# Kernel optimization log

Measured on AMD Instinct MI355X. Metric: run time of the kernel, lower is better.

The kernel has to match this reference:

```python
import math
import jax
import jax.numpy as jnp
from jax import lax

D_MODEL = 1024
BATCH = 16
SEQ = 4096
DEPTH = 1

GRID_W = 64
CTX_LEN = 256
NORM_EPS = 1e-6

POOL_WINDOWS = (2, 4, 8, 16)
N_POOL_GROUPS = 4
POOL_WIDTH = D_MODEL
POOL_GROUP = POOL_WIDTH // N_POOL_GROUPS

SSD_EXPAND = 2
D_INNER = SSD_EXPAND * D_MODEL
HEAD_DIM = 64
N_HEADS = D_INNER // HEAD_DIM
D_STATE = 128
N_BC_GROUPS = 4
CONV_K = 4
CONV_LEFT = CONV_K // 2
CHUNK = 128
N_DIR = 2
SSD_NORM_GROUPS = N_BC_GROUPS
CONV_DIM = D_INNER + 2 * N_BC_GROUPS * D_STATE

N_BRANCH = 2
OFF_POOL_V = 0
OFF_POOL_Z = OFF_POOL_V + POOL_WIDTH
OFF_SSD_Z = OFF_POOL_Z + POOL_WIDTH
OFF_GATE = OFF_SSD_Z + D_INNER
OFF_XBC = OFF_GATE + N_BRANCH * D_MODEL
OFF_DT = OFF_XBC + CONV_DIM
IN_COLS = OFF_DT + N_DIR * N_HEADS


def rmsnorm(x, w):
    xf = x.astype(jnp.float32)
    y = xf * lax.rsqrt(jnp.mean(xf * xf, axis=-1, keepdims=True) + NORM_EPS)
    return (y * w.astype(jnp.float32)).astype(x.dtype)


def adaln(cond, w_ada, b_ada):
    mod = jax.nn.silu(cond) @ w_ada + b_ada
    return jnp.split(mod, 3, axis=-1)


def centred_dwconv(u, w, b):
    l = u.shape[1]
    up = jnp.pad(u, ((0, 0), (CONV_LEFT, CONV_K - 1 - CONV_LEFT), (0, 0)))
    out = up[:, 0:l] * w[0]
    for k in range(1, CONV_K):
        out = out + up[:, k:k + l] * w[k]
    return out + b


def box_mean(v, k, axis):
    n = v.shape[axis]
    lo, hi = k // 2, k - 1 - k // 2
    cs = jnp.cumsum(v.astype(jnp.float32), axis=axis)
    pad = [(0, 0)] * v.ndim
    pad[axis] = (1, 0)
    cs = jnp.pad(cs, pad)
    t = jnp.arange(n)
    i_hi = jnp.minimum(t + hi + 1, n)
    i_lo = jnp.maximum(t - lo, 0)
    s = jnp.take(cs, i_hi, axis=axis) - jnp.take(cs, i_lo, axis=axis)
    shape = [1] * v.ndim
    shape[axis] = n
    cnt = (i_hi - i_lo).astype(jnp.float32).reshape(shape)
    return (s / cnt).astype(v.dtype)


def pool_mixer(v, pool_w, pool_scale, rows):
    b, l, _ = v.shape
    diffs = []
    for gi, k in enumerate(POOL_WINDOWS):
        vg = v[..., gi * POOL_GROUP:(gi + 1) * POOL_GROUP]
        if rows is None:
            m = box_mean(vg, k, 1)
        else:
            vg2 = vg.reshape(b, rows, GRID_W, POOL_GROUP)
            m = box_mean(box_mean(vg2, k, 1), k, 2).reshape(b, l, POOL_GROUP)
        diffs.append(m - vg)
    d = jnp.stack(diffs, axis=2)
    y = jnp.einsum('blgi,gio->blgo', d, pool_w).reshape(b, l, POOL_WIDTH)
    return y * pool_scale


def ssd_prep(xbc_raw, dt_raw, conv_w, conv_b, dt_bias, a_log):
    b, l, _ = xbc_raw.shape
    xbc = jax.nn.silu(centred_dwconv(xbc_raw, conv_w, conv_b))
    bc = N_BC_GROUPS * D_STATE
    xs = xbc[..., :D_INNER].reshape(b, l, N_HEADS, HEAD_DIM)
    Bm = xbc[..., D_INNER:D_INNER + bc].reshape(b, l, N_BC_GROUPS, D_STATE)
    Cm = xbc[..., D_INNER + bc:].reshape(b, l, N_BC_GROUPS, D_STATE)
    dt = jax.nn.softplus((dt_raw.reshape(b, l, N_DIR, N_HEADS) + dt_bias).astype(jnp.float32))
    A = -jnp.exp(a_log.astype(jnp.float32))
    return xs, Bm, Cm, dt, A


def ssd_scan(xs, dt, A, Bm, Cm, h0, with_output):
    b, l, h, p = xs.shape
    g, n = Bm.shape[2], Bm.shape[3]
    r = h // g
    nc = l // CHUNK
    a_cs = jnp.cumsum((dt * A).reshape(b, nc, CHUNK, g, r), axis=2)
    xdt = (xs * dt[..., None].astype(xs.dtype)).reshape(b, nc, CHUNK, g, r, p)
    Br = Bm.reshape(b, nc, CHUNK, g, n)
    a_last = a_cs[:, :, -1]
    to_end = jnp.exp(a_last[:, :, None] - a_cs).astype(xs.dtype)
    states = jnp.einsum('bcjgn,bcjgrp->bcgrpn', Br, xdt * to_end[..., None])
    chunk_decay = jnp.exp(a_last).astype(xs.dtype)
    if h0 is None:
        h0 = jnp.zeros((b, h, p, n), xs.dtype)

    def step(carry, inp):
        s, d = inp
        nxt = d[..., None, None] * carry + s
        return nxt, (carry if with_output else None)

    h_final, h_start = lax.scan(step, h0.reshape(b, g, r, p, n),
                                (jnp.moveaxis(states, 1, 0), jnp.moveaxis(chunk_decay, 1, 0)))
    h_final = h_final.reshape(b, h, p, n)
    if not with_output:
        return None, h_final
    h_start = jnp.moveaxis(h_start, 0, 1)
    Cr = Cm.reshape(b, nc, CHUNK, g, n)
    seg = a_cs[:, :, :, None] - a_cs[:, :, None]
    lower = jnp.tril(jnp.ones((CHUNK, CHUNK), dtype=bool))[:, :, None, None]
    L = jnp.exp(jnp.where(lower, seg, -jnp.inf)).astype(xs.dtype)
    cb = jnp.einsum('bcign,bcjgn->bcijg', Cr, Br)
    y_diag = jnp.einsum('bcijgr,bcjgrp->bcigrp', cb[..., None] * L, xdt)
    y_off = jnp.einsum('bcign,bcgrpn->bcigrp', Cr, h_start) * jnp.exp(a_cs).astype(xs.dtype)[..., None]
    return (y_diag + y_off).reshape(b, l, h, p), h_final


def bidir_ssd(xs, dt, A, Bm, Cm, h0_f, h0_b, with_output):
    fl = lambda t: jnp.flip(t, axis=1)
    y_f, st_f = ssd_scan(xs, dt[:, :, 0], A[0], Bm, Cm, h0_f, with_output)
    y_b, st_b = ssd_scan(fl(xs), fl(dt[:, :, 1]), A[1], fl(Bm), fl(Cm), h0_b, with_output)
    y = (y_f + fl(y_b)) if with_output else None
    return y, st_f, st_b


def gated_group_rmsnorm(y, z, w):
    b, l, d = y.shape
    u = (y * jax.nn.silu(z)).astype(jnp.float32).reshape(b, l, SSD_NORM_GROUPS, d // SSD_NORM_GROUPS)
    u = u * lax.rsqrt(jnp.mean(u * u, axis=-1, keepdims=True) + NORM_EPS)
    return (u.reshape(b, l, d) * w.astype(jnp.float32)).astype(y.dtype)


def mixer(h, w_in, b_merge, pool_w, pool_scale, conv_w, conv_b, dt_bias, a_log, d_skip, ssd_norm,
          w_proj_pool, w_proj_ssd, w_out, h0_f, h0_b, rows):
    b, l, _ = h.shape
    proj = h @ w_in
    v = proj[..., OFF_POOL_V:OFF_POOL_Z]
    z_pool = proj[..., OFF_POOL_Z:OFF_SSD_Z]
    z_ssd = proj[..., OFF_SSD_Z:OFF_GATE]
    gates = jax.nn.sigmoid(proj[..., OFF_GATE:OFF_XBC] + b_merge)
    xbc_raw = proj[..., OFF_XBC:OFF_DT]
    dt_raw = proj[..., OFF_DT:]
    y_pool = pool_mixer(v, pool_w, pool_scale, rows) * jax.nn.silu(z_pool)
    xs, Bm, Cm, dt, A = ssd_prep(xbc_raw, dt_raw, conv_w, conv_b, dt_bias, a_log)
    y_ssd, st_f, st_b = bidir_ssd(xs, dt, A, Bm, Cm, h0_f, h0_b, True)
    y_ssd = (y_ssd + d_skip[:, None] * xs).reshape(b, l, D_INNER)
    y_ssd = gated_group_rmsnorm(y_ssd, z_ssd, ssd_norm)
    merged = gates[..., :D_MODEL] * (y_pool @ w_proj_pool) + gates[..., D_MODEL:] * (y_ssd @ w_proj_ssd)
    return merged @ w_out, st_f, st_b


def context_states(hc, w_in, conv_w, conv_b, dt_bias, a_log):
    proj = hc @ w_in[:, OFF_XBC:]
    xs, Bm, Cm, dt, A = ssd_prep(proj[..., :CONV_DIM], proj[..., CONV_DIM:], conv_w, conv_b, dt_bias, a_log)
    _, st_f, st_b = bidir_ssd(xs, dt, A, Bm, Cm, None, None, False)
    return st_f, st_b


def _normal(key, shape, scale):
    return jax.random.normal(key, shape, jnp.float32) * scale


def setup_inputs(seed: int = 0) -> dict:
    key = jax.random.key(seed)
    ks = jax.random.split(key, 24)
    D = D_MODEL
    dt0 = jnp.exp(jax.random.uniform(ks[12], (DEPTH, N_DIR, N_HEADS), jnp.float32,
                                     minval=math.log(1e-3), maxval=math.log(1e-1)))
    return {
        'x': _normal(ks[0], (BATCH, SEQ, D), 1.0),
        'c': _normal(ks[1], (BATCH, D), 1.0),
        'ctx': _normal(ks[2], (BATCH, CTX_LEN, D), 1.0),
        'c_ctx': _normal(ks[3], (D,), 1.0),
        'w_ada': _normal(ks[4], (DEPTH, D, 3 * D), 0.5 * D ** -0.5),
        'b_ada': _normal(ks[5], (DEPTH, 3 * D), 0.02),
        'norm_pre': 1.0 + _normal(ks[6], (DEPTH, D), 0.05),
        'norm_post': 1.0 + _normal(ks[7], (DEPTH, D), 0.05),
        'w_in': _normal(ks[8], (DEPTH, D, IN_COLS), D ** -0.5),
        'b_merge': _normal(ks[9], (DEPTH, N_BRANCH * D), 0.02),
        'pool_w': _normal(ks[10], (DEPTH, N_POOL_GROUPS, POOL_GROUP, POOL_GROUP), POOL_GROUP ** -0.5),
        'pool_scale': 1.0 + _normal(ks[11], (DEPTH, POOL_WIDTH), 0.05),
        'conv_w': _normal(ks[13], (DEPTH, CONV_K, CONV_DIM), CONV_K ** -0.5),
        'conv_b': _normal(ks[14], (DEPTH, CONV_DIM), 0.02),
        'dt_bias': dt0 + jnp.log(-jnp.expm1(-dt0)),
        'a_log': jnp.log(jax.random.uniform(ks[15], (DEPTH, N_DIR, N_HEADS), jnp.float32, minval=1.0, maxval=16.0)),
        'd_skip': 1.0 + _normal(ks[16], (DEPTH, N_HEADS), 0.05),
        'ssd_norm': 1.0 + _normal(ks[17], (DEPTH, D_INNER), 0.05),
        'w_proj_pool': _normal(ks[18], (DEPTH, POOL_WIDTH, D), POOL_WIDTH ** -0.5),
        'w_proj_ssd': _normal(ks[19], (DEPTH, D_INNER, D), D_INNER ** -0.5),
        'w_out': _normal(ks[20], (DEPTH, D, D), D ** -0.5),
    }


def reference(x, c, ctx, c_ctx, w_ada, b_ada, norm_pre, norm_post, w_in, b_merge, pool_w, pool_scale,
              conv_w, conv_b, dt_bias, a_log, d_skip, ssd_norm, w_proj_pool, w_proj_ssd, w_out):
    rows = x.shape[1] // GRID_W
    for layer in range(DEPTH):
        shift, scale, gate = adaln(c[:, None, :], w_ada[layer], b_ada[layer])
        shift_c, scale_c, gate_c = adaln(c_ctx, w_ada[layer], b_ada[layer])
        hc = rmsnorm(ctx, norm_pre[layer]) * (1.0 + scale_c) + shift_c
        if layer + 1 < DEPTH:
            out_c, st_f, st_b = mixer(hc, w_in[layer], b_merge[layer], pool_w[layer], pool_scale[layer],
                                      conv_w[layer], conv_b[layer], dt_bias[layer], a_log[layer],
                                      d_skip[layer], ssd_norm[layer], w_proj_pool[layer],
                                      w_proj_ssd[layer], w_out[layer], None, None, None)
            ctx_next = ctx + gate_c * rmsnorm(out_c, norm_post[layer])
        else:
            st_f, st_b = context_states(hc, w_in[layer], conv_w[layer], conv_b[layer],
                                        dt_bias[layer], a_log[layer])
            ctx_next = ctx
        hx = rmsnorm(x, norm_pre[layer]) * (1.0 + scale) + shift
        out_x, _, _ = mixer(hx, w_in[layer], b_merge[layer], pool_w[layer], pool_scale[layer],
                            conv_w[layer], conv_b[layer], dt_bias[layer], a_log[layer],
                            d_skip[layer], ssd_norm[layer], w_proj_pool[layer],
                            w_proj_ssd[layer], w_out[layer], st_f, st_b, rows)
        x = x + gate * rmsnorm(out_x, norm_post[layer])
        ctx = ctx_next
    return x
```

## Files before the change

### kernel.hip

```cpp
#include <hip/hip_runtime.h>
#include <hip/hip_cooperative_groups.h>
#include <cstdio>
#include <cstdint>
namespace cg = cooperative_groups;
namespace pg8 {
#define PG8_LAS __attribute__((address_space(3)))
typedef unsigned short bf16_t;
typedef short bf16x8 __attribute__((ext_vector_type(8)));
typedef float f32x4 __attribute__((ext_vector_type(4)));
typedef unsigned u32x4 __attribute__((ext_vector_type(4)));
constexpr int BM = 256, BK = 64, HALF = 128, HTB = HALF * BK * 2  , STAGE_BYTES = 8 * HTB, NXCD = 8, WGM = 8;

__host__ __device__ __forceinline__ int lds_byte(int r, int c) { const int st = (r >> 4) * 2 + (c >> 5), rr = r & 15, cc = c & 31, ob = rr * 64 + cc * 2; return st * 1024 + (ob ^ (((ob >> 9) & 1) << 5)); }
__host__ __device__ __forceinline__ void stage_rc(int b, int& R, int& C) { const int st = b / 1024, sb = b % 1024, swz = sb ^ (((sb >> 9) & 1) << 5); R = (st >> 1) * 16 + swz / 64; C = (st & 1) * 32 + (swz % 64) / 2; }
__host__ __device__ __forceinline__ int perm32(int rho) { const int n = rho >> 4, i = rho & 15; return 8 * (i >> 2) + 4 * n + (i & 3); }

struct Unit { int pm, pn; };
struct Gemm { const bf16_t* A; const bf16_t* Bt; int lda, ldb, K, a_pn_off; };
struct StaticOrder {
    int nM, nN, nwg, G, c;
    __host__ __device__ void init(int M, int N, int G_, int c_) { nM = M / BM; nN = N / BM; nwg = nM * nN; G = G_; c = c_; }
    __host__ __device__ bool next(int i, Unit& u) const {
        const long L = (long)i * G + c; if (L >= nwg) return false;
        int wgid = (int)L; { const int q = nwg / NXCD, r = nwg % NXCD, xcd = wgid % NXCD, off = wgid / NXCD; wgid = (xcd < r ? xcd * (q + 1) : r * (q + 1) + (xcd - r) * q) + off; }
        const int nig = WGM * nN, gid = wgid / nig, fm = gid * WGM, gsz = (nM - fm) < WGM ? (nM - fm) : WGM;
        u.pm = fm + ((wgid % nig) % gsz); u.pn = (wgid % nig) / gsz; return true;
    }
    __device__ __forceinline__ void a_ready(const Unit&) const {}
    __device__ __forceinline__ void done(const Unit&) const {}
};
__device__ __forceinline__ unsigned cvt_pk_bf16(float lo, float hi) { unsigned r; asm volatile("v_cvt_pk_bf16_f32 %0, %1, %2" : "=v"(r) : "v"(lo), "v"(hi)); return r; }
template <class Epi, class Sched, bool ALIGN_EPI = false, bool SP2 = false>
__device__ __forceinline__ void gemm_phase(PG8_LAS unsigned char* lds, const Gemm g, const Sched& S, const Epi& E, int tid_in) {
    int tid_l = tid_in; asm volatile("" : "+v"(tid_l));
    const int tid = tid_l, wid = __builtin_amdgcn_readfirstlane(tid >> 6), lane = tid & 63, wr = wid >> 2, wc = wid & 3, fr = lane & 15, fq = lane >> 4;
    const int K = g.K, nt = K / BK;
    unsigned voffA[2], voffB[2];
#pragma unroll
    for (int i = 0; i < 2; ++i) { int R, C; stage_rc(tid * 16 + i * 8192, R, C); const int Rb = Epi::PERM ? ((R & ~31) + perm32(R & 31)) : R;
        voffA[i] = (unsigned)(R * g.lda + C) * 2u; voffB[i] = (unsigned)(Rb * g.ldb + C) * 2u; }
    const size_t kstep = (size_t)(BK * 2);
    const size_t hstepA = (size_t)HALF * g.lda * 2, hstepB = (size_t)HALF * g.ldb * 2;
    const size_t tstepA = 2 * hstepA, tstepB = 2 * hstepB, pnoffA = (size_t)g.a_pn_off * 2;
    const unsigned ldsw = (unsigned)wid * 1024u;
    const int aoff = lds_byte(wr * 64 + fr, fq * 8), boff = lds_byte(wc * 32 + fr, fq * 8);
#define PG8_SA(b, h) (((b) * 2 + (h)) * HTB)
#define PG8_SB(b, h) ((4 + (b) * 2 + (h)) * HTB)
#define PG8_STAGE(bufoff, gbase, voff) do { _Pragma("unroll") for (int _i = 0; _i < 2; ++_i) \
        __builtin_amdgcn_global_load_lds((const unsigned*)((const char*)(gbase) + (voff)[_i]), (PG8_LAS unsigned*)(lds + (bufoff) + ldsw + _i * 8192), 16, 0, 0); } while (0)
#define PG8_LDA(dst, b, h) do { _Pragma("unroll") for (int m = 0; m < 4; ++m) _Pragma("unroll") for (int k = 0; k < 2; ++k) dst[m][k] = *(const PG8_LAS bf16x8*)(lds + PG8_SA(b, h) + aoff + m * 2048 + k * 1024); } while (0)
#define PG8_LDB(dst, b, h) do { _Pragma("unroll") for (int n = 0; n < 2; ++n) _Pragma("unroll") for (int k = 0; k < 2; ++k) dst[n][k] = *(const PG8_LAS bf16x8*)(lds + PG8_SB(b, h) + boff + n * 2048 + k * 1024); } while (0)
#define PG8_MMA(ai, bj, At, Bt) do { __builtin_amdgcn_s_setprio(1); _Pragma("unroll") for (int m = 0; m < 4; ++m) _Pragma("unroll") for (int n = 0; n < 2; ++n) _Pragma("unroll") for (int k = 0; k < 2; ++k) \
        acc[ai][bj][m][n] = __builtin_amdgcn_mfma_f32_16x16x32_bf16(Bt[n][k], At[m][k], acc[ai][bj][m][n], 0, 0, 0); __builtin_amdgcn_s_setprio(0); } while (0)
#define PG8_WAIT_V(n) asm volatile("s_waitcnt vmcnt(" #n ")" ::: "memory")
// ... 114 lines not shown
constexpr size_t WS_WO = WS_WPS + 4 * MiB;
constexpr size_t WS_PW = WS_WO + 2 * MiB;
constexpr size_t WS_MOD = WS_PW + MiB / 2;
constexpr size_t WS_HC = WS_MOD + al256(17 * 3072 * 4);
constexpr size_t WS_CXBC = WS_HC + (size_t)CT * 1024 * 2;
constexpr size_t WS_CDT = WS_CXBC + (size_t)CT * 3072 * 2;
constexpr size_t WS_CXT = WS_CDT + (size_t)CT * 64 * 4;
constexpr size_t WS_CBT = WS_CXT + (size_t)CT * 2048 * 2;
constexpr size_t WS_CDTV = WS_CBT + (size_t)CT * 512 * 2;
constexpr size_t WS_CACS = WS_CDTV + (size_t)2 * CT * 32 * 4;
constexpr size_t WS_HX = WS_CACS + (size_t)2 * CT * 32 * 4;
constexpr size_t WS_V = WS_HX + (size_t)T * 1024 * 2;
constexpr size_t WS_SZS = WS_V + (size_t)T * 1024 * 2;
constexpr size_t WS_GATES = WS_SZS + (size_t)T * 2048 * 2;
constexpr size_t WS_XBC = WS_GATES + (size_t)T * 2048 * 2;
constexpr size_t WS_DTR = WS_XBC + (size_t)T * 3072 * 2;
constexpr size_t WS_XT = WS_DTR + (size_t)T * 64 * 4;
constexpr size_t WS_CG = WS_XT + (size_t)T * 2048 * 2;
constexpr size_t WS_BT = WS_CG + (size_t)T * 512 * 2;
constexpr size_t WS_GT = WS_BT + (size_t)T * 512 * 2;
constexpr size_t WS_DTV = WS_GT + (size_t)T * 512 * 2;
constexpr size_t WS_ACS = WS_DTV + (size_t)2 * T * 32 * 4;
constexpr size_t WS_END = WS_ACS + (size_t)2 * T * 32 * 4;
constexpr size_t WS_YF = WS_XBC, WS_YP = WS_XBC + (size_t)T * 2048 * 2, WS_YB = WS_HX, WS_MRG = WS_HX;
static_assert(WS_END <= 1024 * MiB, "workspace map");

DI float bflo(unsigned w) { return __uint_as_float(w << 16); }
DI float bfhi(unsigned w) { return __uint_as_float(w & 0xffff0000u); }
DI float silu_f(float x) { return x * __builtin_amdgcn_rcpf(1.f + __expf(-x)); }
DI float sigm_f(float x) { return __builtin_amdgcn_rcpf(1.f + __expf(-x)); }
DI float wave_sum(float v, int lane) {
#pragma unroll
    for (int o = 1; o < 64; o <<= 1) v += __int_as_float(__builtin_amdgcn_ds_bpermute((lane ^ o) << 2, __float_as_int(v)));
    return v;
}
DI u32x4 pack8(const float* o) { u32x4 w; w.x = cvt_pk_bf16(o[0], o[1]); w.y = cvt_pk_bf16(o[2], o[3]); w.z = cvt_pk_bf16(o[4], o[5]); w.w = cvt_pk_bf16(o[6], o[7]); return w; }
DI void unpack8(u32x4 w, float* o) { o[0] = bflo(w.x); o[1] = bfhi(w.x); o[2] = bflo(w.y); o[3] = bfhi(w.y); o[4] = bflo(w.z); o[5] = bfhi(w.z); o[6] = bflo(w.w); o[7] = bfhi(w.w); }
#define MFMA16(a, b, c) __builtin_amdgcn_mfma_f32_16x16x32_bf16((a), (b), (c), 0, 0, 0)

DI int fresh_lane() { unsigned m = ~0u; asm volatile("" : "+s"(m)); int l = (int)__builtin_amdgcn_mbcnt_hi(m, __builtin_amdgcn_mbcnt_lo(m, 0u)); asm volatile("" : "+v"(l)); return l; }
struct EpiInProj {
    static constexpr bool PERM = true, AFTER_DRAIN = false;
    bf16_t *V, *SZP, *SZS, *GATES, *XBC; float* DT; const float* b_merge; int pn_base;
    __device__ __forceinline__ void operator()(const f32x4 (&acc)[2][2][4][2], const pg8::Unit& u, int wr, int wc, int, int) const { const int ln_ = fresh_lane(), fr = ln_ & 15, fq = ln_ >> 4;
        const int pn = u.pn + pn_base; int mode, ldc, colt; bf16_t* O;
        if (pn < 4) { mode = 0; O = V; ldc = 1024; colt = pn * 256; }
        else if (pn < 8) { mode = 1; O = SZP; ldc = 1024; colt = (pn - 4) * 256; }
        else if (pn < 16) { mode = 1; O = SZS; ldc = 2048; colt = (pn - 8) * 256; }
// ... 250 lines not shown
            if (rr == r) ctr[q] = x[q]; } }
#pragma unroll
    for (int q = 0; q < 8; ++q) { LAS float* p = sV + (wq * 8 + q) * 68 + c8 * 8;
        *(LAS f32x4*)p = (f32x4){acc[q][0] * inv_r, acc[q][1] * inv_r, acc[q][2] * inv_r, acc[q][3] * inv_r};
        *(LAS f32x4*)(p + 4) = (f32x4){acc[q][4] * inv_r, acc[q][5] * inv_r, acc[q][6] * inv_r, acc[q][7] * inv_r}; }
    asm volatile("s_waitcnt lgkmcnt(0)" ::: "memory");
    const int wb = wq * 8;
    f32x4 s0 = (f32x4){0.f, 0.f, 0.f, 0.f}, s1 = s0;
    for (int ww = max(wb - lo, 0); ww < min(wb + hi + 1, 64); ++ww) { const LAS float* p = sV + ww * 68 + c8 * 8; s0 += *(const LAS f32x4*)p; s1 += *(const LAS f32x4*)(p + 4); }
#pragma unroll
    for (int q = 0; q < 8; ++q) { const int w = wb + q, w_lo = max(w - lo, 0), w_hi = min(w + hi + 1, 64);
        const float inv_w = 1.f / (float)(w_hi - w_lo); float cv[8]; unpack8(ctr[q], cv); float o[8];
#pragma unroll
        for (int e = 0; e < 4; ++e) { o[e] = s0[e] * inv_w - cv[e]; o[4 + e] = s1[e] * inv_w - cv[4 + e]; }
        *(u32x4*)(dd + ((size_t)(r * 64 + w) * 1024 + ch)) = pack8(o);
        if (q < 7) { const int wa = w + 1 + hi, ws_ = w - lo;
            if (wa < 64) { const LAS float* p = sV + wa * 68 + c8 * 8; s0 += *(const LAS f32x4*)p; s1 += *(const LAS f32x4*)(p + 4); }
            if (ws_ >= 0) { const LAS float* p = sV + ws_ * 68 + c8 * 8; s0 -= *(const LAS f32x4*)p; s1 -= *(const LAS f32x4*)(p + 4); } } }
    asm volatile("s_waitcnt lgkmcnt(0)" ::: "memory");
}
DI void ssd_phase(LAS unsigned char* lds, const unsigned char* ws, const float* d_skip_p, int b0, int vcu, int G, int tid_in) {
    int tid_l = tid_in; asm volatile("" : "+v"(tid_l));
    const int tid = tid_l, wid = __builtin_amdgcn_readfirstlane(tid >> 6), lane = tid & 63, fr = lane & 15, fq = lane >> 4;
    LAS unsigned char* sXT = lds; LAS unsigned char* sHb = lds + 64 * RS;
    LAS float* sDT = (LAS float*)(lds + 2 * 64 * RS); LAS float* sACS = sDT + 128; LAS float* sW = sDT + 256;
    for (int item = vcu; item < NB * 64; item += G) {
        const int dir = item & 1, hh = (item >> 1) & 7, g = (item >> 4) & 3, bl = item >> 6, h = g * 8 + hh, bg = b0 + bl;
        const float dsk = dir == 0 ? d_skip_p[h] : 0.f;
        const unsigned yoff = (unsigned)(dir == 0 ? WS_YF : WS_YB);
        f32x4 accH[4];
#pragma unroll
        for (int pb = 0; pb < 4; ++pb) accH[pb] = (f32x4){0.f, 0.f, 0.f, 0.f};
        u32x4 xt0 = (u32x4){0u, 0u, 0u, 0u}, xt1 = xt0; bf16x8 bt[4], gt[4], cgf[4]; float r_dt = 0.f, r_acs = 0.f, r_alast = 0.f;
#pragma unroll
        for (int ks = 0; ks < 4; ++ks) { bt[ks] = (bf16x8){0, 0, 0, 0, 0, 0, 0, 0}; gt[ks] = bt[ks]; cgf[ks] = bt[ks]; }
        const unsigned lrow = (unsigned)(wid * 16 + fr);
#define SSD_LOAD_XT_DA(s_) do { const int s__ = (s_); unsigned xo, dof, aof; \
        if (s__ < 2) { const int cc = dir == 0 ? s__ : 1 - s__; xo = (unsigned)WS_CXT + (unsigned)((bg * 2 + cc) * 2048 + h * 64) * 256u; const unsigned o = ((unsigned)((dir * 16 + bg) * 32 + h) * 256u + cc * 128) * 4u; dof = (unsigned)WS_CDTV + o; aof = (unsigned)WS_CACS + o; } \
        else { const int c_ = dir == 0 ? s__ - 2 : 33 - s__; xo = (unsigned)WS_XT + (unsigned)((bl * 32 + c_) * 2048 + h * 64) * 256u; const unsigned o = ((unsigned)((dir * NB + bl) * 32 + h) * 4096u + c_ * 128) * 4u; dof = (unsigned)WS_DTV + o; aof = (unsigned)WS_ACS + o; } \
        xt0 = *(const u32x4*)(ws + (xo + tid * 32)); xt1 = *(const u32x4*)(ws + (xo + tid * 32 + 16)); \
        if (tid < 128) { r_dt = *(const float*)(ws + (dof + tid * 4)); r_acs = *(const float*)(ws + (aof + tid * 4)); } r_alast = *(const float*)(ws + (aof + (dir == 0 ? 127 * 4 : 0))); } while (0)
#define SSD_LOAD_BT(s_) do { const int s__ = (s_); unsigned bo; \
        if (s__ < 2) { const int cc = dir == 0 ? s__ : 1 - s__; bo = (unsigned)WS_CBT + (unsigned)((bg * 2 + cc) * 512 + g * 128) * 256u; } \
        else { const int c_ = dir == 0 ? s__ - 2 : 33 - s__; bo = (unsigned)WS_BT + (unsigned)((bl * 32 + c_) * 512 + g * 128) * 256u; } \
        bo += lrow * 256u + fq * 16; \
        _Pragma("unroll") for (int ks = 0; ks < 4; ++ks) bt[ks] = *(const bf16x8*)(ws + (bo + ks * 64)); } while (0)
#define SSD_LOAD_GT_CG(s_) do { const int c_ = dir == 0 ? (s_) - 2 : 33 - (s_); \
        const unsigned go = (unsigned)WS_GT + (unsigned)(((bl * 32 + c_) * 4 + g) * 128) * 256u + lrow * 256u + fq * 16; \
        const unsigned co = (unsigned)WS_CG + ((unsigned)(bl * 4096 + c_ * 128) + lrow) * 1024u + g * 256 + fq * 16; \
        _Pragma("unroll") for (int ks = 0; ks < 4; ++ks) { gt[ks] = *(const bf16x8*)(ws + (go + ks * 64)); cgf[ks] = *(const bf16x8*)(ws + (co + ks * 64)); } } while (0)
        SSD_LOAD_XT_DA(0); SSD_LOAD_BT(0);
        for (int s = 0; s < 34; ++s) {
            { const int row = tid >> 3, cb = (tid & 7) * 32; *(LAS u32x4*)(sXT + row * RS + cb) = xt0; *(LAS u32x4*)(sXT + row * RS + cb + 16) = xt1; }
#pragma unroll
            for (int pb = 0; pb < 4; ++pb) { u32x2 p; p.x = cvt_pk_bf16(accH[pb][0], accH[pb][1]); p.y = cvt_pk_bf16(accH[pb][2], accH[pb][3]);
                *(LAS u32x2*)(sHb + (pb * 16 + fr) * RS + (wid * 16 + fq * 4) * 2) = p; }
            const float alast = r_alast;
            if (tid < 128) { sDT[tid] = r_dt; sACS[tid] = r_acs; sW[tid] = r_dt * __expf(alast - r_acs); }
            __syncthreads();
            if (s + 1 < 34) SSD_LOAD_XT_DA(s + 1);
            if (s >= 2) {
                const int c_ = dir == 0 ? s - 2 : 33 - s;
                f32x4 accO[4], accD[4];
#pragma unroll
                for (int pb = 0; pb < 4; ++pb) { accO[pb] = (f32x4){0.f, 0.f, 0.f, 0.f}; accD[pb] = accO[pb]; }
                int i_l = wid * 16 + fr; asm volatile("" : "+v"(i_l)); const int i = i_l;
                const float acs_i = sACS[i];
#pragma unroll
                for (int ks = 0; ks < 4; ++ks)
#pragma unroll
                    for (int pb = 0; pb < 4; ++pb) { const bf16x8 a = *(const LAS bf16x8*)(sHb + (pb * 16 + fr) * RS + (ks * 32 + fq * 8) * 2); accO[pb] = MFMA16(a, cgf[ks], accO[pb]); }
#pragma unroll
                for (int ks = 0; ks < 4; ++ks) {
                    const bool need = dir == 0 ? (ks <= (wid >> 1)) : (ks >= (wid >> 1));
                    if (need) {
                        const int j0 = ks * 32 + fq * 8;
                        const f32x4 a0 = *(const LAS f32x4*)(sACS + j0), a1 = *(const LAS f32x4*)(sACS + j0 + 4), d0 = *(const LAS f32x4*)(sDT + j0), d1 = *(const LAS f32x4*)(sDT + j0 + 4);
                        float gv[8]; unpack8(__builtin_bit_cast(u32x4, gt[ks]), gv); float mv[8];
#pragma unroll
                        for (int e = 0; e < 8; ++e) { const int j = j0 + e; const float aj = e < 4 ? a0[e & 3] : a1[e & 3], dj = e < 4 ? d0[e & 3] : d1[e & 3];
                            const bool valid = dir == 0 ? (j <= i) : (j >= i);
                            float val = gv[e] * __expf(acs_i - aj) * dj; if (j == i) val += dsk;
                            mv[e] = valid ? val : 0.f; }
                        const bf16x8 mf = __builtin_bit_cast(bf16x8, pack8(mv));
#pragma unroll
                        for (int pb = 0; pb < 4; ++pb) { const bf16x8 a = *(const LAS bf16x8*)(sXT + (pb * 16 + fr) * RS + j0 * 2); accD[pb] = MFMA16(a, mf, accD[pb]); }
                    }
                }
                const float ei = __expf(acs_i);
                unsigned char* yrow = (unsigned char*)ws + (yoff + ((unsigned)(bl * 4096 + c_ * 128 + i) * 2048u + h * 64 + fq * 4) * 2u);
#pragma unroll
                for (int pb = 0; pb < 4; ++pb) { u32x2 p; p.x = cvt_pk_bf16(accD[pb][0] + ei * accO[pb][0], accD[pb][1] + ei * accO[pb][1]); p.y = cvt_pk_bf16(accD[pb][2] + ei * accO[pb][2], accD[pb][3] + ei * accO[pb][3]);
                    *(u32x2*)(yrow + pb * 32) = p; }
            }
            if (s + 1 < 34 && s + 1 >= 2) SSD_LOAD_GT_CG(s + 1);
            { const float dec = __expf(alast);
#pragma unroll
              for (int pb = 0; pb < 4; ++pb) accH[pb] *= dec;
#pragma unroll
              for (int ks = 0; ks < 4; ++ks) { const int j0 = ks * 32 + fq * 8;
                  const f32x4 w0 = *(const LAS f32x4*)(sW + j0), w1 = *(const LAS f32x4*)(sW + j0 + 4);
                  float bv[8]; unpack8(__builtin_bit_cast(u32x4, bt[ks]), bv);
#pragma unroll
                  for (int e = 0; e < 4; ++e) { bv[e] *= w0[e]; bv[4 + e] *= w1[e]; }
                  const bf16x8 bw = __builtin_bit_cast(bf16x8, pack8(bv));
#pragma unroll
                  for (int pb = 0; pb < 4; ++pb) { const bf16x8 xf = *(const LAS bf16x8*)(sXT + (pb * 16 + fr) * RS + j0 * 2); accH[pb] = MFMA16(bw, xf, accH[pb]); } } }
            if (s + 1 < 34) SSD_LOAD_BT(s + 1);
            __syncthreads();
        }
#undef SSD_LOAD_XT_DA
#undef SSD_LOAD_BT
#undef SSD_LOAD_GT_CG
    }
}

struct Args { const float* in[21]; float* out; unsigned char* ws; int ph_lo, ph_hi; };
static_assert(sizeof(Args) == 23 * 8 + 8, "Args has no padding");


#define IN_(k) (args.in[k])
#define x_in IN_(0)
#define c_in IN_(1)
#define ctx IN_(2)
#define c_ctx IN_(3)
#define w_ada IN_(4)
#define b_ada IN_(5)
#define norm_pre IN_(6)
#define norm_post IN_(7)
#define w_in IN_(8)
#define b_merge IN_(9)
#define pool_w IN_(10)
#define pool_scale IN_(11)
#define conv_w IN_(12)
#define conv_b IN_(13)
#define dt_bias IN_(14)
#define a_log IN_(15)
// ... 18 lines not shown
#define CDT WSF(WS_CDT)
#define CDTV WSF(WS_CDTV)
#define CACS WSF(WS_CACS)
#define HX WSB(WS_HX)
#define V WSB(WS_V)
#define SZS WSB(WS_SZS)
#define GATES WSB(WS_GATES)
#define XBC WSB(WS_XBC)
#define DTR WSF(WS_DTR)
#define DTV WSF(WS_DTV)
#define ACS WSF(WS_ACS)
#define XT WSB(WS_XT)
#define CG WSB(WS_CG)
#define BT WSB(WS_BT)
#define GT WSB(WS_GT)
#define YF WSB(WS_YF)
#define YP WSB(WS_YP)
#define YB WSB(WS_YB)
#define MRG WSB(WS_MRG)
__global__ void __launch_bounds__(NTHR, 2) fwd_megakernel(Args args) {
    extern __shared__ __attribute__((aligned(16))) unsigned char lds_raw[];
    cg::grid_group grid = cg::this_grid();
    LAS unsigned char* lds = (LAS unsigned char*)lds_raw;
    const int G = gridDim.x, bx = blockIdx.x, NGW = G * 8, wave_k = __builtin_amdgcn_readfirstlane((int)threadIdx.x >> 6);
    const int lo = args.ph_lo, hi = args.ph_hi;
    int ph = 0;
#ifndef PROBE_MASK
#define PROBE_MASK 0
#endif
#define PHASE_BEGIN(id_) if (lo <= ph && ph < hi) { for (int rep_ = 0; rep_ <= ((PROBE_MASK >> (id_)) & 1); ++rep_) { int tid_l = wave_k * 64 + fresh_lane(); asm volatile("" : "+v"(tid_l)); const int tid = tid_l, lane = tid & 63, wave = wave_k; \
        int vcu_l = (G % 8 == 0) ? (bx % 8) * (G / 8) + bx / 8 : bx; asm volatile("" : "+s"(vcu_l)); const int vcu = vcu_l, gw = vcu * 8 + wave; (void)tid; (void)lane; (void)gw; \
        unsigned char* ws_l = args.ws; asm volatile("" : "+s"(ws_l));
#define PHASE_END } } ++ph; if (lo < ph && ph < hi) grid.sync();

    PHASE_BEGIN(0)
        for (int it = vcu; it < 48; it += G) mod_item(lds, c_in, c_ctx, w_ada, b_ada, MOD, it, tid);
        LAS float* scr = (LAS float*)(lds + wave * 16384);
        constexpr int I_IN = 16 * 290, I_PP = 16 * 32, I_PS = 32 * 32, I_O = 16 * 32, I_PW = 4 * 8;
        for (int it = gw; it < I_IN + I_PP + I_PS + I_O + 4 * I_PW; it += NGW) {
            int r = it;
            if (r < I_IN) { transpose_item(w_in, 1024, 9280, WIN, 1024, 0, scr, r, lane); continue; } r -= I_IN;
            if (r < I_PP) { transpose_item(w_proj_pool, 1024, 1024, WPP, 1024, 0, scr, r, lane); continue; } r -= I_PP;
            if (r < I_PS) { transpose_item(w_proj_ssd, 2048, 1024, WPS, 2048, 0, scr, r, lane); continue; } r -= I_PS;
            if (r < I_O) { transpose_item(w_out, 1024, 1024, WO, 1024, 0, scr, r, lane); continue; } r -= I_O;
            { const int gq = r / I_PW; transpose_item(pool_w + (size_t)gq * 65536, 256, 256, PW, 256, gq * 256, scr, r % I_PW, lane); }
        }
    PHASE_END
    PHASE_BEGIN(1)
        for (int m = gw; m < CT; m += NGW) modnorm_row(ctx + (size_t)m * 1024, norm_pre, MOD + 16 * 3072, HC + (size_t)m * 1024, lane);
        for (int m = gw; m < T; m += NGW) modnorm_row(x_in + (size_t)m * 1024, norm_pre, MOD + (m >> 12) * 3072, HX + (size_t)m * 1024, lane);
    PHASE_END
    for (int grp = 0; grp < NGRP; ++grp) {
        const int b0 = grp * NB; const size_t tok0 = (size_t)b0 * SEQ;
        float* outg = out_p + tok0 * 1024;
        bf16_t* SZP = (bf16_t*)outg; bf16_t* DD = (bf16_t*)outg + (size_t)T * 1024;
        PHASE_BEGIN(2)
// ... 103 lines not shown
#undef DTR
#undef DTV
#undef ACS
#undef XT
#undef CG
#undef BT
#undef GT
#undef YF
#undef YP
#undef YB
#undef MRG
extern "C" void kernel_launch(void* const* d_in, const int* in_sizes, int n_in, void* d_out, int out_size, void* d_ws, size_t ws_size, hipStream_t stream) {
    static int grid = 0;
    if (grid == 0) {
        int dev = 0, cus = 0, per_cu = 0;
        (void)hipGetDevice(&dev); (void)hipDeviceGetAttribute(&cus, hipDeviceAttributeMultiprocessorCount, dev);
        (void)hipFuncSetAttribute((const void*)fwd_megakernel, hipFuncAttributeMaxDynamicSharedMemorySize, LDS_BYTES);
        (void)hipOccupancyMaxActiveBlocksPerMultiprocessor(&per_cu, (const void*)fwd_megakernel, NTHR, LDS_BYTES);
        if (per_cu < 1) per_cu = 1;
        grid = cus * per_cu;
        if (n_in != 21 || ws_size < WS_END) { fprintf(stderr, "kernel_launch: unexpected n_in %d / ws %zu\n", n_in, ws_size); }
        (void)hipGetLastError();
    }
    Args a{};
    for (int i = 0; i < 21; ++i) a.in[i] = (const float*)d_in[i];
    a.out = (float*)d_out; a.ws = (unsigned char*)d_ws; a.ph_lo = 0; a.ph_hi = 1 << 20;
    void* kargs[] = {&a};
    hipError_t e = hipLaunchCooperativeKernel((const void*)fwd_megakernel, dim3(grid), dim3(NTHR), kargs, LDS_BYTES, stream);
    if (e != hipSuccess) fprintf(stderr, "cooperative launch failed: %s (grid %d)\n", hipGetErrorString(e), grid);
}
```

Measured before the change: 4.092 ms.

## Replace grid.sync with hierarchical XCD barrier and pair SSD directions per item

Replaces the cooperative-groups grid barrier between phases with a custom two-level barrier: blocks first arrive on a per-XCD counter, then one leader per XCD arrives on a top-level counter. The counters live in workspace memory that is zeroed with a memset before each launch, and the barrier spins with a timeout. The SSD phase now processes both scan directions for a head in one work item, interleaving their loads and MFMA work. It also folds the exp(acs_i) scaling into the C operand so the separate accO accumulator is gone. The bf16 pack conversion switches from inline asm to a compiler builtin. The change adds an extra grid.sync at kernel start and a memset launch per call, and the barrier relies on relaxed atomics with explicit fences, which adds correctness risk.

After: 3.681 ms. 10.1% less time.

```diff
diff --git a/kernel.hip b/kernel.hip
--- a/kernel.hip
+++ b/kernel.hip
@@ -29,7 +29,9 @@
     __device__ __forceinline__ void a_ready(const Unit&) const {}
     __device__ __forceinline__ void done(const Unit&) const {}
 };
-__device__ __forceinline__ unsigned cvt_pk_bf16(float lo, float hi) { unsigned r; asm volatile("v_cvt_pk_bf16_f32 %0, %1, %2" : "=v"(r) : "v"(lo), "v"(hi)); return r; }
+typedef float f32x2_cv __attribute__((ext_vector_type(2)));
+typedef __bf16 bf16x2_cv __attribute__((ext_vector_type(2)));
+__device__ __forceinline__ unsigned cvt_pk_bf16(float lo, float hi) { const f32x2_cv v = {lo, hi}; const bf16x2_cv b = __builtin_convertvector(v, bf16x2_cv); return __builtin_bit_cast(unsigned, b); }
 template <class Epi, class Sched, bool ALIGN_EPI = false, bool SP2 = false>
 __device__ __forceinline__ void gemm_phase(PG8_LAS unsigned char* lds, const Gemm g, const Sched& S, const Epi& E, int tid_in) {
     int tid_l = tid_in; asm volatile("" : "+v"(tid_l));
@@ -190,8 +192,9 @@
 constexpr size_t WS_DTV = WS_GT + (size_t)T * 512 * 2;
 constexpr size_t WS_ACS = WS_DTV + (size_t)2 * T * 32 * 4;
 constexpr size_t WS_END = WS_ACS + (size_t)2 * T * 32 * 4;
+constexpr size_t WS_BAR = al256(WS_END);
 constexpr size_t WS_YF = WS_XBC, WS_YP = WS_XBC + (size_t)T * 2048 * 2, WS_YB = WS_HX, WS_MRG = WS_HX;
-static_assert(WS_END <= 1024 * MiB, "workspace map");
+static_assert(WS_BAR + 16384 <= 1024 * MiB, "workspace map");
 
 DI float bflo(unsigned w) { return __uint_as_float(w << 16); }
 DI float bfhi(unsigned w) { return __uint_as_float(w & 0xffff0000u); }
@@ -488,97 +491,192 @@
 DI void ssd_phase(LAS unsigned char* lds, const unsigned char* ws, const float* d_skip_p, int b0, int vcu, int G, int tid_in) {
     int tid_l = tid_in; asm volatile("" : "+v"(tid_l));
     const int tid = tid_l, wid = __builtin_amdgcn_readfirstlane(tid >> 6), lane = tid & 63, fr = lane & 15, fq = lane >> 4;
-    LAS unsigned char* sXT = lds; LAS unsigned char* sHb = lds + 64 * RS;
-    LAS float* sDT = (LAS float*)(lds + 2 * 64 * RS); LAS float* sACS = sDT + 128; LAS float* sW = sDT + 256;
-    for (int item = vcu; item < NB * 64; item += G) {
-        const int dir = item & 1, hh = (item >> 1) & 7, g = (item >> 4) & 3, bl = item >> 6, h = g * 8 + hh, bg = b0 + bl;
-        const float dsk = dir == 0 ? d_skip_p[h] : 0.f;
-        const unsigned yoff = (unsigned)(dir == 0 ? WS_YF : WS_YB);
-        f32x4 accH[4];
-#pragma unroll
-        for (int pb = 0; pb < 4; ++pb) accH[pb] = (f32x4){0.f, 0.f, 0.f, 0.f};
-        u32x4 xt0 = (u32x4){0u, 0u, 0u, 0u}, xt1 = xt0; bf16x8 bt[4], gt[4], cgf[4]; float r_dt = 0.f, r_acs = 0.f, r_alast = 0.f;
-#pragma unroll
-        for (int ks = 0; ks < 4; ++ks) { bt[ks] = (bf16x8){0, 0, 0, 0, 0, 0, 0, 0}; gt[ks] = bt[ks]; cgf[ks] = bt[ks]; }
-        const unsigned lrow = (unsigned)(wid * 16 + fr);
-#define SSD_LOAD_XT_DA(s_) do { const int s__ = (s_); unsigned xo, dof, aof; \
-        if (s__ < 2) { const int cc = dir == 0 ? s__ : 1 - s__; xo = (unsigned)WS_CXT + (unsigned)((bg * 2 + cc) * 2048 + h * 64) * 256u; const unsigned o = ((unsigned)((dir * 16 + bg) * 32 + h) * 256u + cc * 128) * 4u; dof = (unsigned)WS_CDTV + o; aof = (unsigned)WS_CACS + o; } \
-        else { const int c_ = dir == 0 ? s__ - 2 : 33 - s__; xo = (unsigned)WS_XT + (unsigned)((bl * 32 + c_) * 2048 + h * 64) * 256u; const unsigned o = ((unsigned)((dir * NB + bl) * 32 + h) * 4096u + c_ * 128) * 4u; dof = (unsigned)WS_DTV + o; aof = (unsigned)WS_ACS + o; } \
-        xt0 = *(const u32x4*)(ws + (xo + tid * 32)); xt1 = *(const u32x4*)(ws + (xo + tid * 32 + 16)); \
-        if (tid < 128) { r_dt = *(const float*)(ws + (dof + tid * 4)); r_acs = *(const float*)(ws + (aof + tid * 4)); } r_alast = *(const float*)(ws + (aof + (dir == 0 ? 127 * 4 : 0))); } while (0)
-#define SSD_LOAD_BT(s_) do { const int s__ = (s_); unsigned bo; \
-        if (s__ < 2) { const int cc = dir == 0 ? s__ : 1 - s__; bo = (unsigned)WS_CBT + (unsigned)((bg * 2 + cc) * 512 + g * 128) * 256u; } \
-        else { const int c_ = dir == 0 ? s__ - 2 : 33 - s__; bo = (unsigned)WS_BT + (unsigned)((bl * 32 + c_) * 512 + g * 128) * 256u; } \
-        bo += lrow * 256u + fq * 16; \
-        _Pragma("unroll") for (int ks = 0; ks < 4; ++ks) bt[ks] = *(const bf16x8*)(ws + (bo + ks * 64)); } while (0)
-#define SSD_LOAD_GT_CG(s_) do { const int c_ = dir == 0 ? (s_) - 2 : 33 - (s_); \
-        const unsigned go = (unsigned)WS_GT + (unsigned)(((bl * 32 + c_) * 4 + g) * 128) * 256u + lrow * 256u + fq * 16; \
-        const unsigned co = (unsigned)WS_CG + ((unsigned)(bl * 4096 + c_ * 128) + lrow) * 1024u + g * 256 + fq * 16; \
-        _Pragma("unroll") for (int ks = 0; ks < 4; ++ks) { gt[ks] = *(const bf16x8*)(ws + (go + ks * 64)); cgf[ks] = *(const bf16x8*)(ws + (co + ks * 64)); } } while (0)
-        SSD_LOAD_XT_DA(0); SSD_LOAD_BT(0);
+    constexpr int TILE = 64 * RS, OFF_HB = 2 * TILE, OFF_SC = 4 * TILE;
+    const unsigned lb = (unsigned)(size_t)lds;
+    unsigned a_frag = lb + fr * RS + fq * 16, a_f = lb + OFF_SC + fq * 32, a_xw = lb + (tid >> 3) * RS + (tid & 7) * 32, a_hw = lb + OFF_HB + fr * RS + wid * 32 + fq * 8, a_sw = lb + OFF_SC + tid * 4,
+             a_ai = lb + OFF_SC + 512 + (wid * 16 + fr) * 4;
+    asm volatile("" : "+v"(a_frag), "+v"(a_f), "+v"(a_xw), "+v"(a_hw), "+v"(a_sw), "+v"(a_ai));
+    unsigned ln_bt = (wid * 16 + fr) * 256 + fq * 16, ln_cg = (wid * 16 + fr) * 1024 + fq * 16, ln_xt = tid * 32, ln_da = tid * 4, ln_y = (wid * 16 + fr) * 4096 + fq * 8;
+    asm volatile("" : "+v"(ln_bt), "+v"(ln_cg), "+v"(ln_xt), "+v"(ln_da), "+v"(ln_y));
+#define XTF(q, pb, ks) (*(const LAS bf16x8*)(a_frag + ((q) * TILE + (pb) * 16 * RS + (ks) * 64)))
+#define HBF(q, pb, ks) (*(const LAS bf16x8*)(a_frag + (OFF_HB + (q) * TILE + (pb) * 16 * RS + (ks) * 64)))
+#define SCV(q, arr, ks, half) (*(const LAS f32x4*)(a_f + ((q) * 1536 + (arr) * 512 + (ks) * 128 + (half) * 16)))
+    for (int pair = vcu; pair < NB * 32; pair += G) {
+        const int hh = pair & 7, g = (pair >> 3) & 3, bl = pair >> 5, h = g * 8 + hh, bg = b0 + bl;
+        const float dsk = d_skip_p[h];
+        f32x4 accH[2][4];
+        u32x4 xt0[2], xt1[2]; bf16x8 bt[2][4], gt[2][4], cgf[2][4]; float r_dt[2], r_acs[2], r_alast[2];
+#pragma unroll
+        for (int q = 0; q < 2; ++q) { xt0[q] = (u32x4){0u, 0u, 0u, 0u}; xt1[q] = xt0[q]; r_dt[q] = 0.f; r_acs[q] = 0.f; r_alast[q] = 0.f;
+#pragma unroll
+            for (int k = 0; k < 4; ++k) { accH[q][k] = (f32x4){0.f, 0.f, 0.f, 0.f}; bt[q][k] = (bf16x8){0, 0, 0, 0, 0, 0, 0, 0}; gt[q][k] = bt[q][k]; cgf[q][k] = bt[q][k]; } }
+#define UNI(v_) asm volatile("" : "+s"(v_))
+#define SSD_LOAD_XT_DA(q, s_) do { const int s__ = (s_); unsigned xo, dof, aof; \
+        if (s__ < 2) { const int cc = q == 0 ? s__ : 1 - s__; xo = (unsigned)WS_CXT + (unsigned)((bg * 2 + cc) * 2048 + h * 64) * 256u; const unsigned o = ((unsigned)((q * 16 + bg) * 32 + h) * 256u + cc * 128) * 4u; dof = (unsigned)WS_CDTV + o; aof = (unsigned)WS_CACS + o; } \
+        else { const int c_ = q == 0 ? s__ - 2 : 33 - s__; xo = (unsigned)WS_XT + (unsigned)((bl * 32 + c_) * 2048 + h * 64) * 256u; const unsigned o = ((unsigned)((q * NB + bl) * 32 + h) * 4096u + c_ * 128) * 4u; dof = (unsigned)WS_DTV + o; aof = (unsigned)WS_ACS + o; } \
+        UNI(xo); UNI(dof); UNI(aof); const unsigned char* xp = ws + xo; const unsigned char* dp = ws + dof; const unsigned char* ap = ws + aof; \
+        xt0[q] = *(const u32x4*)(xp + ln_xt); xt1[q] = *(const u32x4*)(xp + ln_xt + 16); \
+        if (tid < 128) { r_dt[q] = *(const float*)(dp + ln_da); r_acs[q] = *(const float*)(ap + ln_da); } r_alast[q] = *(const float*)(ap + (q == 0 ? 127 * 4 : 0)); } while (0)
+#define SSD_LOAD_BT(q, s_) do { const int s__ = (s_); unsigned bo; \
+        if (s__ < 2) { const int cc = q == 0 ? s__ : 1 - s__; bo = (unsigned)WS_CBT + (unsigned)((bg * 2 + cc) * 512 + g * 128) * 256u; } \
+        else { const int c_ = q == 0 ? s__ - 2 : 33 - s__; bo = (unsigned)WS_BT + (unsigned)((bl * 32 + c_) * 512 + g * 128) * 256u; } \
+        UNI(bo); const unsigned char* bp = ws + bo; \
+        _Pragma("unroll") for (int ks = 0; ks < 4; ++ks) bt[q][ks] = *(const bf16x8*)(bp + ln_bt + ks * 64); } while (0)
+#define SSD_LOAD_GT_CG(q, s_) do { const int c_ = q == 0 ? (s_) - 2 : 33 - (s_); \
+        unsigned go = (unsigned)WS_GT + (unsigned)(((bl * 32 + c_) * 4 + g) * 128) * 256u, co = (unsigned)WS_CG + (unsigned)(bl * 4096 + c_ * 128) * 1024u + g * 256; \
+        UNI(go); UNI(co); const unsigned char* gp = ws + go; const unsigned char* cp_ = ws + co; \
+        _Pragma("unroll") for (int ks = 0; ks < 4; ++ks) { gt[q][ks] = *(const bf16x8*)(gp + ln_bt + ks * 64); cgf[q][ks] = *(const bf16x8*)(cp_ + ln_cg + ks * 64); } } while (0)
+        SSD_LOAD_XT_DA(0, 0); SSD_LOAD_XT_DA(1, 0); SSD_LOAD_BT(0, 0); SSD_LOAD_BT(1, 0);
         for (int s = 0; s < 34; ++s) {
-            { const int row = tid >> 3, cb = (tid & 7) * 32; *(LAS u32x4*)(sXT + row * RS + cb) = xt0; *(LAS u32x4*)(sXT + row * RS + cb + 16) = xt1; }
-#pragma unroll
-            for (int pb = 0; pb < 4; ++pb) { u32x2 p; p.x = cvt_pk_bf16(accH[pb][0], accH[pb][1]); p.y = cvt_pk_bf16(accH[pb][2], accH[pb][3]);
-                *(LAS u32x2*)(sHb + (pb * 16 + fr) * RS + (wid * 16 + fq * 4) * 2) = p; }
-            const float alast = r_alast;
-            if (tid < 128) { sDT[tid] = r_dt; sACS[tid] = r_acs; sW[tid] = r_dt * __expf(alast - r_acs); }
+            float alast[2];
+#pragma unroll
+            for (int q = 0; q < 2; ++q) {
+                *(LAS u32x4*)(a_xw + q * TILE) = xt0[q]; *(LAS u32x4*)(a_xw + (q * TILE + 16)) = xt1[q];
+#pragma unroll
+                for (int pb = 0; pb < 4; ++pb) { u32x2 pk; pk.x = cvt_pk_bf16(accH[q][pb][0], accH[q][pb][1]); pk.y = cvt_pk_bf16(accH[q][pb][2], accH[q][pb][3]);
+                    *(LAS u32x2*)(a_hw + (q * TILE + pb * 16 * RS)) = pk; }
+                alast[q] = r_alast[q];
+                if (tid < 128) { *(LAS float*)(a_sw + q * 1536) = r_dt[q]; *(LAS float*)(a_sw + (q * 1536 + 512)) = r_acs[q]; *(LAS float*)(a_sw + (q * 1536 + 1024)) = r_dt[q] * __expf(alast[q] - r_acs[q]); }
+            }
             __syncthreads();
-            if (s + 1 < 34) SSD_LOAD_XT_DA(s + 1);
+            if (s + 1 < 34) { SSD_LOAD_XT_DA(0, s + 1); SSD_LOAD_XT_DA(1, s + 1); }
             if (s >= 2) {
-                const int c_ = dir == 0 ? s - 2 : 33 - s;
-                f32x4 accO[4], accD[4];
-#pragma unroll
-                for (int pb = 0; pb < 4; ++pb) { accO[pb] = (f32x4){0.f, 0.f, 0.f, 0.f}; accD[pb] = accO[pb]; }
+#pragma unroll
+              for (int q = 0; q < 2; ++q) {
+                const int c_ = q == 0 ? s - 2 : 33 - s;
+                f32x4 accD[4];
+#pragma unroll
+                for (int pb = 0; pb < 4; ++pb) accD[pb] = (f32x4){0.f, 0.f, 0.f, 0.f};
                 int i_l = wid * 16 + fr; asm volatile("" : "+v"(i_l)); const int i = i_l;
-                const float acs_i = sACS[i];
-#pragma unroll
-                for (int ks = 0; ks < 4; ++ks)
-#pragma unroll
-                    for (int pb = 0; pb < 4; ++pb) { const bf16x8 a = *(const LAS bf16x8*)(sHb + (pb * 16 + fr) * RS + (ks * 32 + fq * 8) * 2); accO[pb] = MFMA16(a, cgf[ks], accO[pb]); }
+                const float acs_i = *(const LAS float*)(a_ai + q * 1536);
+                const float ei = __expf(acs_i);
+#pragma unroll
+                for (int ks = 0; ks < 4; ++ks) { float cv[8]; unpack8(__builtin_bit_cast(u32x4, cgf[q][ks]), cv);
+#pragma unroll
+                    for (int e = 0; e < 8; ++e) cv[e] *= ei;
+                    const bf16x8 cs = __builtin_bit_cast(bf16x8, pack8(cv));
+#pragma unroll
+                    for (int pb = 0; pb < 4; ++pb) { const bf16x8 a = HBF(q, pb, ks); accD[pb] = MFMA16(a, cs, accD[pb]); } }
 #pragma unroll
                 for (int ks = 0; ks < 4; ++ks) {
-                    const bool need = dir == 0 ? (ks <= (wid >> 1)) : (ks >= (wid >> 1));
+                    const bool need = q == 0 ? (ks <= (wid >> 1)) : (ks >= (wid >> 1));
                     if (need) {
                         const int j0 = ks * 32 + fq * 8;
-                        const f32x4 a0 = *(const LAS f32x4*)(sACS + j0), a1 = *(const LAS f32x4*)(sACS + j0 + 4), d0 = *(const LAS f32x4*)(sDT + j0), d1 = *(const LAS f32x4*)(sDT + j0 + 4);
-                        float gv[8]; unpack8(__builtin_bit_cast(u32x4, gt[ks]), gv); float mv[8];
+                        const f32x4 a0 = SCV(q, 1, ks, 0), a1 = SCV(q, 1, ks, 1), d0 = SCV(q, 0, ks, 0), d1 = SCV(q, 0, ks, 1);
+                        float gv[8]; unpack8(__builtin_bit_cast(u32x4, gt[q][ks]), gv); float mv[8];
 #pragma unroll
                         for (int e = 0; e < 8; ++e) { const int j = j0 + e; const float aj = e < 4 ? a0[e & 3] : a1[e & 3], dj = e < 4 ? d0[e & 3] : d1[e & 3];
-                            const bool valid = dir == 0 ? (j <= i) : (j >= i);
-                            float val = gv[e] * __expf(acs_i - aj) * dj; if (j == i) val += dsk;
+                            const bool valid = q == 0 ? (j <= i) : (j >= i);
+                            float val = gv[e] * __expf(acs_i - aj) * dj; if (q == 0 && j == i) val += dsk;
                             mv[e] = valid ? val : 0.f; }
                         const bf16x8 mf = __builtin_bit_cast(bf16x8, pack8(mv));
 #pragma unroll
-                        for (int pb = 0; pb < 4; ++pb) { const bf16x8 a = *(const LAS bf16x8*)(sXT + (pb * 16 + fr) * RS + j0 * 2); accD[pb] = MFMA16(a, mf, accD[pb]); }
+                        for (int pb = 0; pb < 4; ++pb) { const bf16x8 a = XTF(q, pb, ks); accD[pb] = MFMA16(a, mf, accD[pb]); }
                     }
                 }
-                const float ei = __expf(acs_i);
-                unsigned char* yrow = (unsigned char*)ws + (yoff + ((unsigned)(bl * 4096 + c_ * 128 + i) * 2048u + h * 64 + fq * 4) * 2u);
-#pragma unroll
-                for (int pb = 0; pb < 4; ++pb) { u32x2 p; p.x = cvt_pk_bf16(accD[pb][0] + ei * accO[pb][0], accD[pb][1] + ei * accO[pb][1]); p.y = cvt_pk_bf16(accD[pb][2] + ei * accO[pb][2], accD[pb][3] + ei * accO[pb][3]);
-                    *(u32x2*)(yrow + pb * 32) = p; }
+                unsigned yo = (unsigned)(q == 0 ? WS_YF : WS_YB) + ((unsigned)(bl * 4096 + c_ * 128) * 2048u + h * 64) * 2u; UNI(yo);
+                unsigned char* yrow = (unsigned char*)ws + yo + ln_y;
+#pragma unroll
+                for (int pb = 0; pb < 4; ++pb) { u32x2 pk; pk.x = cvt_pk_bf16(accD[pb][0], accD[pb][1]); pk.y = cvt_pk_bf16(accD[pb][2], accD[pb][3]);
+                    *(u32x2*)(yrow + pb * 32) = pk; }
+                if (s + 1 < 34) SSD_LOAD_GT_CG(q, s + 1);
+              }
+            } else if (s + 1 >= 2) { SSD_LOAD_GT_CG(0, s + 1); SSD_LOAD_GT_CG(1, s + 1); }
+#pragma unroll
+            for (int q = 0; q < 2; ++q) {
+                const float dec = __expf(alast[q]);
+#pragma unroll
+                for (int pb = 0; pb < 4; ++pb) accH[q][pb] *= dec;
+#pragma unroll
+                for (int ks = 0; ks < 4; ++ks) {
+                    const f32x4 w0 = SCV(q, 2, ks, 0), w1 = SCV(q, 2, ks, 1);
+                    float bv[8]; unpack8(__builtin_bit_cast(u32x4, bt[q][ks]), bv);
+#pragma unroll
+                    for (int e = 0; e < 4; ++e) { bv[e] *= w0[e]; bv[4 + e] *= w1[e]; }
+                    const bf16x8 bw = __builtin_bit_cast(bf16x8, pack8(bv));
+#pragma unroll
+                    for (int pb = 0; pb < 4; ++pb) { const bf16x8 xf = XTF(q, pb, ks); accH[q][pb] = MFMA16(bw, xf, accH[q][pb]); } }
+                if (s + 1 < 34) SSD_LOAD_BT(q, s + 1);
             }
-            if (s + 1 < 34 && s + 1 >= 2) SSD_LOAD_GT_CG(s + 1);
-            { const float dec = __expf(alast);
-#pragma unroll
-              for (int pb = 0; pb < 4; ++pb) accH[pb] *= dec;
-#pragma unroll
-              for (int ks = 0; ks < 4; ++ks) { const int j0 = ks * 32 + fq * 8;
-                  const f32x4 w0 = *(const LAS f32x4*)(sW + j0), w1 = *(const LAS f32x4*)(sW + j0 + 4);
-                  float bv[8]; unpack8(__builtin_bit_cast(u32x4, bt[ks]), bv);
-#pragma unroll
-                  for (int e = 0; e < 4; ++e) { bv[e] *= w0[e]; bv[4 + e] *= w1[e]; }
-                  const bf16x8 bw = __builtin_bit_cast(bf16x8, pack8(bv));
-#pragma unroll
-                  for (int pb = 0; pb < 4; ++pb) { const bf16x8 xf = *(const LAS bf16x8*)(sXT + (pb * 16 + fr) * RS + j0 * 2); accH[pb] = MFMA16(bw, xf, accH[pb]); } } }
-            if (s + 1 < 34) SSD_LOAD_BT(s + 1);
             __syncthreads();
         }
 #undef SSD_LOAD_XT_DA
 #undef SSD_LOAD_BT
 #undef SSD_LOAD_GT_CG
-    }
+#undef UNI
+#undef XTF
+#undef HBF
+#undef SCV
+    }
+}
+
+#define RLX_AGENT __ATOMIC_RELAXED, __HIP_MEMORY_SCOPE_AGENT
+#define XB_TMO      128
+#define XB_XCNT(j)  (256  + 64 * (j))
+#define XB_XSUB(j)  (1280 + 64 * (j))
+#define XB_XGEN(j)  (2304 + 64 * (j))
+#define XB_TOP      3328
+#define XB_TOPGEN   3392
+#define XCD_BAR_WORDS 3456
+#define XB_SPIN_CAP (1u << 18)
+
+__device__ __forceinline__ unsigned xb_ld(unsigned* p)              { return __hip_atomic_load(p, __ATOMIC_RELAXED, __HIP_MEMORY_SCOPE_AGENT); }
+__device__ __forceinline__ unsigned xb_add(unsigned* p, unsigned v) { return __hip_atomic_fetch_add(p, v, __ATOMIC_RELAXED, __HIP_MEMORY_SCOPE_AGENT); }
+__device__ __forceinline__ unsigned xb_xcc_id() { return (unsigned)__builtin_amdgcn_s_getreg((3 << 11) | 20) & 0xFu; }
+#define XB_SPIN(cond, bar) do { unsigned _sp = 0; while (cond) { __builtin_amdgcn_s_sleep(1); \
+    if ((++_sp & 255u) == 0u) { if (xb_ld(&(bar)[XB_TMO])) break; if (_sp > XB_SPIN_CAP) { atomicAdd(&(bar)[XB_TMO], 1u); break; } } } } while (0)
+
+struct XcdBarrier {
+    unsigned* bar; unsigned x;
+    volatile LAS unsigned* st;
+};
+
+__device__ __forceinline__ XcdBarrier xcd_barrier_post(unsigned* bar, volatile LAS unsigned* st) {
+    XcdBarrier b; b.bar = bar; b.x = xb_xcc_id(); b.st = st;
+    if (threadIdx.x == 0) (void)xb_add(&bar[XB_XCNT(b.x)], 1u);
+    return b;
+}
+__device__ __forceinline__ void xcd_barrier_complete(unsigned* bar, unsigned x, unsigned& nloc, unsigned& nx) {
+    const unsigned G = gridDim.x * gridDim.y * gridDim.z;
+    unsigned sum, cnt, mine, sp = 0u;
+    for (;;) {
+        sum = 0u; cnt = 0u; mine = 0u;
+#pragma unroll
+        for (unsigned j = 0; j < 16; ++j) { const unsigned c = xb_ld(&bar[XB_XCNT(j)]); sum += c; cnt += (c > 0u) ? 1u : 0u; mine = (j == x) ? c : mine; }
+        if (sum == G) break;
+        __builtin_amdgcn_s_sleep(1);
+        if ((++sp & 255u) == 0u) { if (xb_ld(&bar[XB_TMO])) break; if (sp > XB_SPIN_CAP) { atomicAdd(&bar[XB_TMO], 1u); break; } }
+    }
+    nloc = mine > 0u ? mine : 1u; nx = cnt > 0u ? cnt : 1u;
+}
+
+__device__ __forceinline__ void xcd_barrier(const XcdBarrier& b, bool leader) {
+    asm volatile("s_waitcnt vmcnt(0)" ::: "memory");
+    __syncthreads();
+    if (leader) {
+        unsigned* bar = b.bar;
+        __builtin_amdgcn_s_waitcnt(0);
+        unsigned nloc = b.st[0], nx = b.st[1];
+        if (nloc == 0u) { xcd_barrier_complete(bar, b.x, nloc, nx); b.st[0] = nloc; b.st[1] = nx; }
+        const unsigned old = xb_add(&bar[XB_XSUB(b.x)], 1u);
+        const unsigned gen = old / nloc;
+        if (old + 1u == (gen + 1u) * nloc) {
+            __builtin_amdgcn_fence(__ATOMIC_RELEASE, "agent");
+            asm volatile("s_waitcnt vmcnt(0)" ::: "memory");
+            const unsigned og = xb_add(&bar[XB_TOP], 1u);
+            const unsigned tg = og / nx;
+            if (og + 1u == (tg + 1u) * nx) xb_add(&bar[XB_TOPGEN], 1u);
+            else XB_SPIN(xb_ld(&bar[XB_TOPGEN]) == tg, bar);
+            __builtin_amdgcn_fence(__ATOMIC_ACQUIRE, "agent");
+            xb_add(&bar[XB_XGEN(b.x)], 1u);
+            asm volatile("s_waitcnt vmcnt(0)" ::: "memory");
+        } else {
+            XB_SPIN(xb_ld(&bar[XB_XGEN(b.x)]) == gen, bar);
+            __builtin_amdgcn_fence(__ATOMIC_ACQUIRE, "agent");
+            asm volatile("s_waitcnt vmcnt(0)" ::: "memory");
+        }
+    }
+    __syncthreads();
 }
 
 struct Args { const float* in[21]; float* out; unsigned char* ws; int ph_lo, ph_hi; };
@@ -643,6 +741,10 @@
     extern __shared__ __attribute__((aligned(16))) unsigned char lds_raw[];
     cg::grid_group grid = cg::this_grid();
     LAS unsigned char* lds = (LAS unsigned char*)lds_raw;
+    grid.sync();
+    { volatile LAS unsigned* st0 = (volatile LAS unsigned*)(lds + LDS_BYTES - 64); if (threadIdx.x < 16) st0[threadIdx.x] = 0u; }
+    __syncthreads();
+    const XcdBarrier bar = xcd_barrier_post((unsigned*)(args.ws + WS_BAR), (volatile LAS unsigned*)(lds + LDS_BYTES - 64));
     const int G = gridDim.x, bx = blockIdx.x, NGW = G * 8, wave_k = __builtin_amdgcn_readfirstlane((int)threadIdx.x >> 6);
     const int lo = args.ph_lo, hi = args.ph_hi;
     int ph = 0;
@@ -652,7 +754,7 @@
 #define PHASE_BEGIN(id_) if (lo <= ph && ph < hi) { for (int rep_ = 0; rep_ <= ((PROBE_MASK >> (id_)) & 1); ++rep_) { int tid_l = wave_k * 64 + fresh_lane(); asm volatile("" : "+v"(tid_l)); const int tid = tid_l, lane = tid & 63, wave = wave_k; \
         int vcu_l = (G % 8 == 0) ? (bx % 8) * (G / 8) + bx / 8 : bx; asm volatile("" : "+s"(vcu_l)); const int vcu = vcu_l, gw = vcu * 8 + wave; (void)tid; (void)lane; (void)gw; \
         unsigned char* ws_l = args.ws; asm volatile("" : "+s"(ws_l));
-#define PHASE_END } } ++ph; if (lo < ph && ph < hi) grid.sync();
+#define PHASE_END } } ++ph; if (lo < ph && ph < hi) xcd_barrier(bar, wave_k == 0 && fresh_lane() == 0);
 
     PHASE_BEGIN(0)
         for (int it = vcu; it < 48; it += G) mod_item(lds, c_in, c_ctx, w_ada, b_ada, MOD, it, tid);
@@ -802,6 +904,7 @@
         if (n_in != 21 || ws_size < WS_END) { fprintf(stderr, "kernel_launch: unexpected n_in %d / ws %zu\n", n_in, ws_size); }
         (void)hipGetLastError();
     }
+    (void)hipMemsetAsync((char*)d_ws + WS_BAR, 0, 16384, stream);
     Args a{};
     for (int i = 0; i < 21; ++i) a.in[i] = (const float*)d_in[i];
     a.out = (float*)d_out; a.ws = (unsigned char*)d_ws; a.ph_lo = 0; a.ph_hi = 1 << 20;
```
